# Optimization experiments

Hardware: AMD Instinct MI355X
Metric: run time of the kernel (lower is better)

Reference implementation:

```python
import math
import jax, jax.numpy as jnp
from jax import lax

D_MODEL = 2048
BATCH = 1
SEQ = 16384
DEPTH = 4

HEAD_DIM = 128
N_HEADS_A = D_MODEL // HEAD_DIM
N_HEADS_B = D_MODEL // HEAD_DIM
N_KV_GROUPS = 4
HEADS_PER_GROUP = N_HEADS_B // N_KV_GROUPS
D_FF = 4 * D_MODEL
N_A_LAYERS = DEPTH // 2
N_B_LAYERS = DEPTH - N_A_LAYERS
Q_BLOCK = 128
CMP_BLOCK = 32
CMP_STRIDE = 16
CMP_HIDDEN = 256
SEL_BLOCK = 64
N_SELECTED = 16
SEL_RATIO = SEL_BLOCK // CMP_STRIDE
WINDOW = 512
N_BUCKETS = 32
REL_MAX_DIST = 2048
ALPHA = (2.0 * DEPTH) ** 0.25
BETA = (8.0 * DEPTH) ** -0.25
LN_EPS = 1e-5
FORCED_SCORE = 1e4
NEG_BIG = -1e30


def layer_norm(x, g, b):
    xf = x.astype(jnp.float32)
    mu = jnp.mean(xf, axis=-1, keepdims=True)
    var = jnp.mean(jnp.square(xf - mu), axis=-1, keepdims=True)
    y = (xf - mu) * lax.rsqrt(var + LN_EPS)
    return (y * g + b).astype(x.dtype)


def masked_softmax(logits, mask):
    logits = jnp.where(mask, logits, NEG_BIG)
    m = jnp.max(logits, axis=-1, keepdims=True)
    e = jnp.where(mask, jnp.exp(logits - m), 0.0)
    return e / jnp.maximum(jnp.sum(e, axis=-1, keepdims=True), 1e-30)


def rel_bucket(dist):
    n = jnp.maximum(dist, 0)
    exact = N_BUCKETS // 2
    nf = jnp.maximum(n, 1).astype(jnp.float32)
    large = exact + (jnp.log(nf / exact) / math.log(REL_MAX_DIST / exact) * (N_BUCKETS - exact)).astype(jnp.int32)
    large = jnp.minimum(large, N_BUCKETS - 1)
    return jnp.where(n < exact, n, large)


def sq_relu_mlp(x, w1, w2):
    return jnp.square(jax.nn.relu(x @ w1)) @ w2


def fox_attention(x, w_in, b_f, w_o):
    B, S, _ = x.shape
    H, dh = N_HEADS_A, HEAD_DIM
    proj = x @ w_in
    q = proj[..., :H * dh].reshape(B, S, H, dh).transpose(0, 2, 1, 3) * (dh ** -0.5)
    k = proj[..., H * dh:2 * H * dh].reshape(B, S, H, dh).transpose(0, 2, 1, 3)
    v = proj[..., 2 * H * dh:3 * H * dh].reshape(B, S, H, dh).transpose(0, 2, 1, 3)
    log_f = jax.nn.log_sigmoid((proj[..., 3 * H * dh:] + b_f).astype(jnp.float32))
    cum = jnp.cumsum(log_f, axis=1).transpose(0, 2, 1)
    key_pos = jnp.arange(S)

    def block(i):
        t0 = i * Q_BLOCK
        t = t0 + jnp.arange(Q_BLOCK)
        qb = lax.dynamic_slice_in_dim(q, t0, Q_BLOCK, axis=2)
        cb = lax.dynamic_slice_in_dim(cum, t0, Q_BLOCK, axis=2)
        logits = jnp.einsum('bhqd,bhkd->bhqk', qb, k).astype(jnp.float32) + (cb[..., :, None] - cum[..., None, :])
        p = masked_softmax(logits, key_pos[None, :] <= t[:, None])
        o = jnp.einsum('bhqk,bhkd->bqhd', p.astype(v.dtype), v)
        return o.reshape(B, Q_BLOCK, H * dh)

    out = lax.map(block, jnp.arange(S // Q_BLOCK))
    out = out.transpose(1, 0, 2, 3).reshape(B, S, H * dh)
    return out @ w_o


def compress_blocks(kv_raw, pos, w1, w2):
    B, G, S, dh = kv_raw.shape
    chunks = kv_raw.reshape(B, G, S // CMP_STRIDE, CMP_STRIDE, dh)
    blocks = jnp.concatenate([chunks[:, :, :-1], chunks[:, :, 1:]], axis=3) + pos
    flat = blocks.reshape(B, G, blocks.shape[2], CMP_BLOCK * dh)
    return jax.nn.gelu(flat @ w1) @ w2


def shared_kv(h, kv_w, cmp_pos_k, cmp_pos_v, cmp_k_w1, cmp_k_w2, cmp_v_w1, cmp_v_w2):
    B, S, _ = h.shape
    kv = (h @ kv_w).reshape(B, S, 6, N_KV_GROUPS, HEAD_DIM).transpose(2, 0, 3, 1, 4)
    k_cmp = compress_blocks(kv[0], cmp_pos_k, cmp_k_w1, cmp_k_w2)
    v_cmp = compress_blocks(kv[1], cmp_pos_v, cmp_v_w1, cmp_v_w2)
    return k_cmp, v_cmp, kv[2], kv[3], kv[4], kv[5]


def nsa_attention(x, w_in, w_o, rel_bias, k_cmp, v_cmp, k_sel, v_sel, k_win, v_win):
    B, S, _ = x.shape
    H, G, R, dh = N_HEADS_B, N_KV_GROUPS, HEADS_PER_GROUP, HEAD_DIM
    proj = x @ w_in
    q = proj[..., :H * dh].reshape(B, S, G, R, dh).transpose(0, 2, 3, 1, 4) * (dh ** -0.5)
    gates = jax.nn.sigmoid(proj[..., H * dh:].astype(jnp.float32)).reshape(B, S, H, 3).astype(x.dtype)
    n_cmp = k_cmp.shape[2]
    n_sel_blocks = S // SEL_BLOCK
    n_top = min(N_SELECTED, n_sel_blocks)
    table = rel_bias.T.reshape(G, R, N_BUCKETS)
    cmp_end = jnp.arange(n_cmp) * CMP_STRIDE + CMP_BLOCK - 1
    k_win_p = jnp.pad(k_win, ((0, 0), (0, 0), (WINDOW, 0), (0, 0)))
    v_win_p = jnp.pad(v_win, ((0, 0), (0, 0), (WINDOW, 0), (0, 0)))
    b_idx = jnp.arange(B)[:, None, None, None]
    g_idx = jnp.arange(G)[:, None, None, None][None]
    g_idx = g_idx.reshape(1, G, 1, 1)
    gi = jnp.arange(G).reshape(1, G, 1, 1, 1)
    ri = jnp.arange(R).reshape(1, 1, R, 1, 1)
    j_blk = jnp.arange(n_sel_blocks)

    def block(i):
        t0 = i * Q_BLOCK
        t = t0 + jnp.arange(Q_BLOCK)
        qb = lax.dynamic_slice_in_dim(q, t0, Q_BLOCK, axis=3)
        d_c = t[:, None] - cmp_end[None, :]
        lg = jnp.einsum('bgrqd,bgnd->bgrqn', qb, k_cmp).astype(jnp.float32) + table[:, :, rel_bucket(d_c)]
        p_cmp = masked_softmax(lg, d_c >= 0)
        o_cmp = jnp.einsum('bgrqn,bgnd->bgrqd', p_cmp.astype(v_cmp.dtype), v_cmp)
        imp = jnp.pad(jnp.sum(p_cmp, axis=2), ((0, 0), (0, 0), (0, 0), (1, 1)))
        imp_sel = imp[..., :-1].reshape(B, G, Q_BLOCK, n_sel_blocks, SEL_RATIO).sum(-1) + imp[..., SEL_RATIO::SEL_RATIO]
        blk_t = t // SEL_BLOCK
        forced = (j_blk[None, :] == 0) | (j_blk[None, :] == blk_t[:, None]) | (j_blk[None, :] == blk_t[:, None] - 1)
        valid = j_blk[None, :] <= blk_t[:, None]
        score = jnp.where(forced, FORCED_SCORE, jnp.where(valid, imp_sel, -1.0))
        _, top = lax.top_k(score, n_top)
        tok = (top[..., None] * SEL_BLOCK + jnp.arange(SEL_BLOCK)).reshape(B, G, Q_BLOCK, n_top * SEL_BLOCK)
        ks = k_sel[b_idx, g_idx, tok]
        vs = v_sel[b_idx, g_idx, tok]
        d_s = t[:, None] - tok
        lg = jnp.einsum('bgrqd,bgqld->bgrql', qb, ks).astype(jnp.float32) + table[gi, ri, rel_bucket(d_s)[:, :, None]]
        p = masked_softmax(lg, (d_s >= 0)[:, :, None])
        o_sel = jnp.einsum('bgrql,bgqld->bgrqd', p.astype(vs.dtype), vs)
        kw = lax.dynamic_slice_in_dim(k_win_p, t0, WINDOW + Q_BLOCK, axis=2)
        vw = lax.dynamic_slice_in_dim(v_win_p, t0, WINDOW + Q_BLOCK, axis=2)
        s = t0 - WINDOW + jnp.arange(WINDOW + Q_BLOCK)
        d_w = t[:, None] - s[None, :]
        mask_w = (s[None, :] >= 0) & (d_w >= 0) & (d_w < WINDOW)
        lg = jnp.einsum('bgrqd,bgkd->bgrqk', qb, kw).astype(jnp.float32) + table[:, :, rel_bucket(d_w)]
        p = masked_softmax(lg, mask_w)
        o_win = jnp.einsum('bgrqk,bgkd->bgrqd', p.astype(vw.dtype), vw)
        to_bqhd = lambda o: o.transpose(0, 3, 1, 2, 4).reshape(B, Q_BLOCK, H, dh)
        g = lax.dynamic_slice_in_dim(gates, t0, Q_BLOCK, axis=1)
        out = g[..., 0:1] * to_bqhd(o_cmp) + g[..., 1:2] * to_bqhd(o_sel) + g[..., 2:3] * to_bqhd(o_win)
        return out.reshape(B, Q_BLOCK, H * dh)

    out = lax.map(block, jnp.arange(S // Q_BLOCK))
    out = out.transpose(1, 0, 2, 3).reshape(B, S, H * dh)
    return out @ w_o


def setup_inputs(seed: int = 0) -> dict:
    key = jax.random.key(seed)
    ks = jax.random.split(key, 24)
    D, dh, G = D_MODEL, HEAD_DIM, N_KV_GROUPS
    nrm = lambda k, shape, scale: jax.random.normal(k, shape, jnp.float32) * scale
    x = nrm(ks[0], (BATCH, SEQ, D), 1.0)
    fox_w_in = jnp.concatenate([
        nrm(ks[1], (N_A_LAYERS, D, 2 * N_HEADS_A * dh), D ** -0.5),
        nrm(ks[2], (N_A_LAYERS, D, N_HEADS_A * dh), BETA * D ** -0.5),
        nrm(ks[3], (N_A_LAYERS, D, N_HEADS_A), D ** -0.5),
    ], axis=-1)
    fox_b_f = 2.0 + nrm(ks[4], (N_A_LAYERS, N_HEADS_A), 1.0)
    fox_w_o = nrm(ks[5], (N_A_LAYERS, D, D), BETA * D ** -0.5)
    nsa_w_in = nrm(ks[6], (N_B_LAYERS, D, N_HEADS_B * dh + 3 * N_HEADS_B), D ** -0.5)
    nsa_w_o = nrm(ks[7], (N_B_LAYERS, D, D), BETA * D ** -0.5)
    slot_scale = jnp.array([1.0, BETA, 1.0, BETA, 1.0, BETA], jnp.float32)[None, :, None]
    kv_w = (nrm(ks[8], (D, 6, G * dh), D ** -0.5) * slot_scale).reshape(D, 6 * G * dh)
    cmp_pos_k = nrm(ks[9], (CMP_BLOCK, dh), 0.1)
    cmp_pos_v = nrm(ks[10], (CMP_BLOCK, dh), 0.1)
    cmp_k_w1 = nrm(ks[11], (CMP_BLOCK * dh, CMP_HIDDEN), (CMP_BLOCK * dh) ** -0.5)
    cmp_k_w2 = nrm(ks[12], (CMP_HIDDEN, dh), CMP_HIDDEN ** -0.5)
    cmp_v_w1 = nrm(ks[13], (CMP_BLOCK * dh, CMP_HIDDEN), (CMP_BLOCK * dh) ** -0.5)
    cmp_v_w2 = nrm(ks[14], (CMP_HIDDEN, dh), CMP_HIDDEN ** -0.5)
    rel_bias = nrm(ks[15], (N_BUCKETS, N_HEADS_B), 0.5)
    mlp_w1 = nrm(ks[16], (DEPTH, D, D_FF), D ** -0.5)
    mlp_w2 = nrm(ks[17], (DEPTH, D_FF, D), BETA * D_FF ** -0.5)
    ln1_g = 1.0 + nrm(ks[18], (DEPTH, D), 0.02)
    ln1_b = nrm(ks[19], (DEPTH, D), 0.02)
    ln2_g = 1.0 + nrm(ks[20], (DEPTH, D), 0.02)
    ln2_b = nrm(ks[21], (DEPTH, D), 0.02)
    return {"x": x, "fox_w_in": fox_w_in, "fox_b_f": fox_b_f, "fox_w_o": fox_w_o,
            "nsa_w_in": nsa_w_in, "nsa_w_o": nsa_w_o, "kv_w": kv_w,
            "cmp_pos_k": cmp_pos_k, "cmp_pos_v": cmp_pos_v,
            "cmp_k_w1": cmp_k_w1, "cmp_k_w2": cmp_k_w2, "cmp_v_w1": cmp_v_w1, "cmp_v_w2": cmp_v_w2,
            "rel_bias": rel_bias, "mlp_w1": mlp_w1, "mlp_w2": mlp_w2,
            "ln1_g": ln1_g, "ln1_b": ln1_b, "ln2_g": ln2_g, "ln2_b": ln2_b}


def reference(x, fox_w_in, fox_b_f, fox_w_o, nsa_w_in, nsa_w_o, kv_w,
              cmp_pos_k, cmp_pos_v, cmp_k_w1, cmp_k_w2, cmp_v_w1, cmp_v_w2,
              rel_bias, mlp_w1, mlp_w2, ln1_g, ln1_b, ln2_g, ln2_b):
    h = x
    kv = None
    for layer in range(DEPTH):
        if layer < N_A_LAYERS:
            mix = fox_attention(h, fox_w_in[layer], fox_b_f[layer], fox_w_o[layer])
        else:
            b = layer - N_A_LAYERS
            mix = nsa_attention(h, nsa_w_in[b], nsa_w_o[b], rel_bias, *kv)
        h = layer_norm(ALPHA * h + mix, ln1_g[layer], ln1_b[layer])
        h = layer_norm(ALPHA * h + sq_relu_mlp(h, mlp_w1[layer], mlp_w2[layer]), ln2_g[layer], ln2_b[layer])
        if layer == N_A_LAYERS - 1:
            kv = shared_kv(h, kv_w, cmp_pos_k, cmp_pos_v, cmp_k_w1, cmp_k_w2, cmp_v_w1, cmp_v_w2)
    return h
```

## Files before the change

### kernel.hip

```cpp
#include <hip/hip_runtime.h>
#include <hip/hip_cooperative_groups.h>
#include <hip/hip_fp16.h>
#include <cstdio>
#include <cstdint>
namespace cg = cooperative_groups;
namespace pg8 {
#define PG8_LAS __attribute__((address_space(3)))
typedef unsigned short bf16_t;
typedef short bf16x8 __attribute__((ext_vector_type(8)));
typedef float f32x4 __attribute__((ext_vector_type(4)));
typedef unsigned u32x4 __attribute__((ext_vector_type(4)));
constexpr int BM = 256, BK = 64, HALF = 128, HTB = HALF * BK * 2  , STAGE_BYTES = 8 * HTB, NXCD = 8, WGM = 8;

__host__ __device__ __forceinline__ int lds_byte(int r, int c) { const int st = (r >> 4) * 2 + (c >> 5), rr = r & 15, cc = c & 31, ob = rr * 64 + cc * 2; return st * 1024 + (ob ^ (((ob >> 9) & 1) << 5)); }
__host__ __device__ __forceinline__ void stage_rc(int b, int& R, int& C) { const int st = b / 1024, sb = b % 1024, swz = sb ^ (((sb >> 9) & 1) << 5); R = (st >> 1) * 16 + swz / 64; C = (st & 1) * 32 + (swz % 64) / 2; }
__host__ __device__ __forceinline__ int perm32(int rho) { const int n = rho >> 4, i = rho & 15; return 8 * (i >> 2) + 4 * n + (i & 3); }

struct Unit { int pm, pn; };
struct Gemm { const bf16_t* A; const bf16_t* Bt; int M, N, K, lda; };

struct StaticOrder {
    int nM, nN, nwg, G, c;
    __host__ __device__ void init(int M, int N, int G_, int c_) { nM = M / BM; nN = N / BM; nwg = nM * nN; G = G_; c = c_; }
    __host__ __device__ bool next(int i, Unit& u) const {
// ... 103 lines not shown
#undef PG8_SA
#undef PG8_SB
#undef PG8_STAGE
#undef PG8_LDA
#undef PG8_LDB
#undef PG8_MMA
#undef PG8_WAIT_V
#undef PG8_WAIT_L
#undef PG8_BAR
#undef PG8_SCHED
}
}

#define LAS __attribute__((address_space(3)))
using pg8::bf16_t; using pg8::bf16x8; using pg8::f32x4; using pg8::u32x4; using pg8::Unit; using pg8::cvt_pk_bf16;
typedef short s16x4 __attribute__((ext_vector_type(4)));
typedef float f32x16 __attribute__((ext_vector_type(16)));
typedef unsigned u32x2 __attribute__((ext_vector_type(2)));

constexpr int S_ = 16384, DM = 2048, FF = 8192, NH = 16, DH = 128, NG = 4;
constexpr int NFOX = 6400, NNSA = 2304, NKV = 3072;
constexpr float ALPHA_ = 1.6817928305074292f;
constexpr float QSCALE = 0.08838834764831845f;
constexpr float L2E = 1.4426950408889634f;
constexpr float LN_EPS_ = 1e-5f;

constexpr size_t MiB = 1u << 20;
constexpr size_t WS_WFOXIN = 0;
constexpr size_t WS_WFOXO  = 50 * MiB;
constexpr size_t WS_WNSAIN = 66 * MiB;
constexpr size_t WS_WNSAO  = 84 * MiB;
constexpr size_t WS_WKV    = 100 * MiB;
constexpr size_t WS_W1     = 112 * MiB;
constexpr size_t WS_W2     = 240 * MiB;
constexpr size_t WS_WC1    = 368 * MiB;
constexpr size_t WS_HBF    = 372 * MiB;
constexpr size_t WS_PRE    = 436 * MiB;
constexpr size_t WS_A      = 564 * MiB;
constexpr size_t WS_KV     = 820 * MiB;
constexpr size_t WS_RAWK   = 916 * MiB;
constexpr size_t WS_RAWV   = 933 * MiB;
constexpr size_t WS_VT     = 950 * MiB;
constexpr size_t WS_CH     = 966 * MiB;
constexpr size_t WS_KC     = 970 * MiB;
constexpr size_t WS_VC     = 971 * MiB;
constexpr size_t WS_CUM    = 972 * MiB;
constexpr size_t WS_FLOG   = 973 * MiB;
constexpr size_t WS_GATE   = 974 * MiB;
constexpr size_t WS_LUT    = 977 * MiB;
constexpr size_t WS_CBP    = 977 * MiB + 256 * 1024;
constexpr size_t WS_CB     = 977 * MiB + 512 * 1024;
constexpr size_t WS_NRM    = 977 * MiB + 768 * 1024;
constexpr size_t WS_KF     = 978 * MiB;
constexpr size_t WS_END    = 994 * MiB;

constexpr int SHM_K = 16384, SHM_V = 16384;
constexpr int L_V = 0, L_K = 32768, L_WS = 65536, L_CK = 65536 + 2048, L_LUT = 69632, L_END = 69632 + 32768;
constexpr int LDS_BYTES = 147456;

__device__ __forceinline__ u32x4 pack8bf(f32x4 a, f32x4 b) { u32x4 w; w.x = cvt_pk_bf16(a[0], a[1]); w.y = cvt_pk_bf16(a[2], a[3]); w.z = cvt_pk_bf16(b[0], b[1]); w.w = cvt_pk_bf16(b[2], b[3]); return w; }
__device__ __forceinline__ float log_sigmoid_f(float x) { return fminf(x, 0.f) - log1pf(__expf(-fabsf(x))); }
__device__ __forceinline__ float sigmoid_f(float x) { return 1.f / (1.f + __expf(-x)); }
__device__ __forceinline__ float gelu_tanh_f(float x) { const float u = 0.7978845608028654f * (x + 0.044715f * x * x * x); const float t = 1.f - 2.f / (__expf(2.f * u) + 1.f); return 0.5f * x * (1.f + t); }

struct EpiFoxQKV {
    static constexpr bool PERM = true, AFTER_DRAIN = false;
    bf16_t* q; float* flog; const float* bfg;
    __device__ __forceinline__ void operator()(const f32x4 (&acc)[2][2][4][2], const Unit& u, int wr, int wc, int fr, int fq) const {
        const int row0 = u.pm * 256 + wr * 64 + fr; const int colt = u.pn * 256;
        if (colt < 6144) {
            const int t = colt >> 11; bf16_t* base = q + (size_t)t * ((size_t)S_ * DM); const float sc = t == 0 ? QSCALE : 1.f;
            const int c0 = colt - t * 2048 + wc * 32 + 8 * fq;
#pragma unroll
            for (int ai = 0; ai < 2; ++ai)
#pragma unroll
                for (int m = 0; m < 4; ++m) { bf16_t* rowp = base + (size_t)(row0 + ai * 128 + m * 16) * DM + c0;
#pragma unroll
                    for (int bj = 0; bj < 2; ++bj) *(u32x4*)(rowp + bj * 128) = pack8bf(acc[ai][bj][m][0] * sc, acc[ai][bj][m][1] * sc); }
        } else if (wc == 0 && fq < 2) {
            float bb[8];
#pragma unroll
            for (int e = 0; e < 8; ++e) bb[e] = bfg[8 * fq + e];
#pragma unroll
            for (int ai = 0; ai < 2; ++ai)
#pragma unroll
                for (int m = 0; m < 4; ++m) { float* rowp = flog + (size_t)(row0 + ai * 128 + m * 16) * 16 + 8 * fq;
                    f32x4 a = acc[ai][0][m][0], b = acc[ai][0][m][1], oa, ob;
#pragma unroll
                    for (int e = 0; e < 4; ++e) { oa[e] = log_sigmoid_f(a[e] + bb[e]); ob[e] = log_sigmoid_f(b[e] + bb[4 + e]); }
                    *(f32x4*)rowp = oa; *(f32x4*)(rowp + 4) = ob; }
        }
    }
};
struct EpiNsaQ {
    static constexpr bool PERM = true, AFTER_DRAIN = false;
    bf16_t* q; float* gates;
    __device__ __forceinline__ void operator()(const f32x4 (&acc)[2][2][4][2], const Unit& u, int wr, int wc, int fr, int fq) const {
        const int row0 = u.pm * 256 + wr * 64 + fr; const int colt = u.pn * 256;
        if (colt < 2048) {
            const int c0 = colt + wc * 32 + 8 * fq;
#pragma unroll
            for (int ai = 0; ai < 2; ++ai)
#pragma unroll
                for (int m = 0; m < 4; ++m) { bf16_t* rowp = q + (size_t)(row0 + ai * 128 + m * 16) * DM + c0;
#pragma unroll
                    for (int bj = 0; bj < 2; ++bj) *(u32x4*)(rowp + bj * 128) = pack8bf(acc[ai][bj][m][0] * QSCALE, acc[ai][bj][m][1] * QSCALE); }
        } else { const int c0 = wc * 32 + 8 * fq;
// ... 36 lines not shown
                for (int bj = 0; bj < 2; ++bj) { f32x4 a = acc[ai][bj][m][0], b = acc[ai][bj][m][1];
#pragma unroll
                    for (int e = 0; e < 4; ++e) { a[e] = fmaxf(a[e], 0.f); a[e] *= a[e]; b[e] = fmaxf(b[e], 0.f); b[e] *= b[e]; }
                    *(u32x4*)(rowp + bj * 128) = pack8bf(a, b); } }
    }
};
__device__ __forceinline__ int vt_pos(int ko) { return ((ko & 15) >> 2) * 8 + ((ko >> 4) << 2) + (ko & 3); }
struct EpiKV {
    static constexpr bool PERM = true, AFTER_DRAIN = false;
    bf16_t* kv; bf16_t* rawk; bf16_t* rawv; bf16_t* vt; bf16_t* kf;
    __device__ __forceinline__ void operator()(const f32x4 (&acc)[2][2][4][2], const Unit& u, int wr, int wc, int fr, int fq) const {
        const int row0 = u.pm * 256 + wr * 64 + fr;
#pragma unroll
        for (int bj = 0; bj < 2; ++bj) {
            const int cg_ = u.pn * 256 + bj * 128; const int slot = cg_ >> 9, g = (cg_ & 511) >> 7; const int d0 = wc * 32 + 8 * fq;
#pragma unroll
            for (int ai = 0; ai < 2; ++ai)
#pragma unroll
                for (int m = 0; m < 4; ++m) { const int row = row0 + ai * 128 + m * 16; const f32x4 a = acc[ai][bj][m][0], b = acc[ai][bj][m][1];
                    if (slot < 2) { bf16_t* dst = (slot == 0 ? rawk : rawv) + ((size_t)g * S_ + row) * 128 + d0; *(u32x4*)dst = pack8bf(a, b); }
                    else if (slot == 2) { const int blk = row >> 6, kin = row & 63;
                        *(u32x4*)(kf + ((size_t)((g * 256 + blk) * 16 + (kin >> 4) * 4 + wc)) * 512 + (fq * 16 + (kin & 15)) * 8) = pack8bf(a, b); }
                    else if (slot == 3) { const u32x4 w = pack8bf(a, b); const int blk = row >> 6, kin = row & 63, pos = vt_pos(kin & 31);
                        bf16_t* dst = vt + ((size_t)((g * 256 + blk) * 16 + (wc * 2 + (fq >> 1)) * 2 + (kin >> 5))) * 512 + ((pos >> 3) * 16 + (fq & 1) * 8) * 8 + (pos & 7);
                        dst[0] = (bf16_t)(w.x & 0xffffu); dst[8] = (bf16_t)(w.x >> 16); dst[16] = (bf16_t)(w.y & 0xffffu); dst[24] = (bf16_t)(w.y >> 16);
                        dst[32] = (bf16_t)(w.z & 0xffffu); dst[40] = (bf16_t)(w.z >> 16); dst[48] = (bf16_t)(w.w & 0xffffu); dst[56] = (bf16_t)(w.w >> 16); }
                    else { *(u32x4*)(kv + (size_t)row * NKV + cg_ + d0) = pack8bf(a, b); } }
        }
    }
};
struct EpiCmp1 {
    static constexpr bool PERM = true, AFTER_DRAIN = false;
    bf16_t* O; const float* bias;
    __device__ __forceinline__ void operator()(const f32x4 (&acc)[2][2][4][2], const Unit& u, int wr, int wc, int fr, int fq) const {
        const int row0 = u.pm * 256 + wr * 64 + fr; const int c0 = wc * 32 + 8 * fq;
#pragma unroll
        for (int bj = 0; bj < 2; ++bj) { const f32x4 b0 = *(const f32x4*)(bias + c0 + bj * 128), b1 = *(const f32x4*)(bias + c0 + bj * 128 + 4);
#pragma unroll
            for (int ai = 0; ai < 2; ++ai)
#pragma unroll
                for (int m = 0; m < 4; ++m) { f32x4 a = acc[ai][bj][m][0] + b0, b = acc[ai][bj][m][1] + b1;
#pragma unroll
                    for (int e = 0; e < 4; ++e) { a[e] = gelu_tanh_f(a[e]); b[e] = gelu_tanh_f(b[e]); }
                    *(u32x4*)(O + (size_t)(row0 + ai * 128 + m * 16) * 256 + c0 + bj * 128) = pack8bf(a, b); } }
    }
};

__device__ __forceinline__ unsigned f2bf(float f) { unsigned u = __builtin_bit_cast(unsigned, f); return (u + 0x7fffu + ((u >> 16) & 1u)) >> 16; }
__device__ __forceinline__ unsigned pk2(float lo, float hi) { return f2bf(lo) | (f2bf(hi) << 16); }
__device__ __forceinline__ float wave_sum(float v) {
#pragma unroll
    for (int o = 1; o < 64; o <<= 1) v += __shfl_xor(v, o);
    return v;
}
__device__ __forceinline__ float wave_max(float v) {
#pragma unroll
    for (int o = 1; o < 64; o <<= 1) v = fmaxf(v, __shfl_xor(v, o));
    return v;
}
__device__ __forceinline__ void transpose_item(const float* W, int K, int ld, int ncols, bf16_t* WT, LAS float* scr, int item, int lane) {
    const int nblk = ncols / 32, kb = item / nblk, nb = item % nblk, k0 = 64 * kb, n0 = 32 * nb;
#pragma unroll 8
    for (int i = 0; i < 32; ++i) { const int kk = 2 * i + (lane >> 5); scr[kk * 33 + (lane & 31)] = W[(size_t)(k0 + kk) * ld + n0 + (lane & 31)]; }
    asm volatile("s_waitcnt lgkmcnt(0)" ::: "memory");
    const int c = lane & 7;
#pragma unroll
    for (int j = 0; j < 4; ++j) { const int n = (lane >> 3) + 8 * j; const LAS float* s = scr + (8 * c) * 33 + n;
        u32x4 o; o.x = pk2(s[0 * 33], s[1 * 33]); o.y = pk2(s[2 * 33], s[3 * 33]); o.z = pk2(s[4 * 33], s[5 * 33]); o.w = pk2(s[6 * 33], s[7 * 33]);
        *(u32x4*)(WT + (size_t)(n0 + n) * K + k0 + 8 * c) = o; }
    asm volatile("s_waitcnt lgkmcnt(0)" ::: "memory");
}
__device__ __forceinline__ int rel_bucket_dev(int n) {
    if (n < 16) return n;
    int lg = 16 + (int)(__logf((float)n / 16.0f) / 4.852030263919617f * 16.0f);
    return lg > 31 ? 31 : lg;
}

struct Params { const float* in[20]; float* out; unsigned char* ws; };
typedef const Params __attribute__((address_space(4)))* KP;
#define KARGS() ({ KP q_ = (KP)__builtin_amdgcn_kernarg_segment_ptr(); asm volatile("" : "+s"(q_)); q_; })
enum { I_X = 0, I_FOXWIN, I_FOXBF, I_FOXWO, I_NSAWIN, I_NSAWO, I_KVW, I_POSK, I_POSV, I_CK1, I_CK2, I_CV1, I_CV2, I_RELB, I_W1, I_W2, I_LN1G, I_LN1B, I_LN2G, I_LN2B };

__device__ __forceinline__ void prologue(KP p, LAS unsigned char* lds) {
    int tid_ = threadIdx.x; asm volatile("" : "+v"(tid_));
    const int tid = tid_, lane = tid & 63, wave = tid >> 6;
    const int gw = blockIdx.x * 8 + wave, NGW = gridDim.x * 8;
    LAS float* scr = (LAS float*)(lds + wave * 16384);
    unsigned char* ws = p->ws;
    long base = 0;
#define TR(src, K, ld, ncols, dst) do { const long n_ = (long)((K) / 64) * ((ncols) / 32); \
        for (long it = gw; it < n_; it += NGW) transpose_item((src), (K), (ld), (ncols), (dst), scr, (int)it, lane); } while (0)
    for (int L = 0; L < 2; ++L) {
        TR(p->in[I_FOXWIN] + (size_t)L * DM * 6160, DM, 6160, 6144, (bf16_t*)(ws + WS_WFOXIN) + (size_t)L * NFOX * DM);
        TR(p->in[I_FOXWO] + (size_t)L * DM * DM, DM, DM, DM, (bf16_t*)(ws + WS_WFOXO) + (size_t)L * DM * DM);
        TR(p->in[I_NSAWIN] + (size_t)L * DM * 2096, DM, 2096, 2048, (bf16_t*)(ws + WS_WNSAIN) + (size_t)L * NNSA * DM);
        TR(p->in[I_NSAWO] + (size_t)L * DM * DM, DM, DM, DM, (bf16_t*)(ws + WS_WNSAO) + (size_t)L * DM * DM);
    }
    TR(p->in[I_KVW], DM, NKV, NKV, (bf16_t*)(ws + WS_WKV));
    for (int L = 0; L < 4; ++L) {
        TR(p->in[I_W1] + (size_t)L * DM * FF, DM, FF, FF, (bf16_t*)(ws + WS_W1) + (size_t)L * FF * DM);
        TR(p->in[I_W2] + (size_t)L * FF * DM, FF, DM, DM, (bf16_t*)(ws + WS_W2) + (size_t)L * DM * FF);
    }
    TR(p->in[I_CK1], 4096, 256, 256, (bf16_t*)(ws + WS_WC1));
    TR(p->in[I_CV1], 4096, 256, 256, (bf16_t*)(ws + WS_WC1) + (size_t)256 * 4096);
#undef TR
    (void)base;
// ... 314 lines not shown
    int g_loaded = -1;
    for (int it = blockIdx.x; it < 1024; it += gridDim.x) {
        const int g = it & 3, tile = 2 * (it >> 3) + ((it >> 2) & 1);
        if (g != g_loaded) {
            __syncthreads();
            for (int i = tid; i < 4 * 2048; i += 512) lut[i] = lutg[g * 4 * 2048 + i];
            __syncthreads();
            g_loaded = g;
        }
        {
            const int t0 = tile * 64;
            {
                const int r = wid & 3, th = wid >> 2, h = g * 4 + r;
                int tid_ = threadIdx.x; asm volatile("" : "+v"(tid_));
                const int lane = tid_ & 63, r32 = lane & 31, hi = lane >> 5;
                const int t_w0 = t0 + 32 * th, t_lane = t_w0 + r32;
                bf16x8 qr[8];
#pragma unroll
                for (int d0 = 0; d0 < 8; ++d0) qr[d0] = *(const bf16x8*)(Q + (size_t)t_lane * DM + h * 128 + d0 * 16 + hi * 8);
                const float g0 = gates[(size_t)t_lane * 48 + h * 3 + 0], g2 = gates[(size_t)t_lane * 48 + h * 3 + 2];
                FL a; a.K = kc + (size_t)g * 1024 * 128; a.V = vc + (size_t)g * 1024 * 128; a.kstride = 128; a.vstride = 128; a.j_lo = 0; a.j_hi = (t0 / 16 + 2) / 64 + 1;
                a.cum = nullptr; a.cq = 0.f; a.t_lane = t_lane; a.t_w0 = t_w0; a.lut = lut + r * 2048; a.imp = imp + ((size_t)h * S_ + t_lane) * 256;
                float m = -1e30f, l = 0.f; f32x16 o[4];
#pragma unroll
                for (int d_ = 0; d_ < 4; ++d_)
#pragma unroll
                    for (int rr = 0; rr < 16; ++rr) o[d_][rr] = 0.f;
                flash_loop<1>(lds, a, qr, m, l, o, 0.f);
                const float inv_l = l > 0.f ? 1.f / l : 0.f;
                flash_loop<2>(lds, a, qr, m, l, o, inv_l);
                float* Pw = partial + (size_t)t_w0 * DM + h * 128;
                int lo_ = 4 * hi * DM + r32; asm volatile("" : "+v"(lo_));
                if (hi == 0) li_l[r32] = g0; asm volatile("s_waitcnt lgkmcnt(0)" ::: "memory");
#pragma unroll
                for (int rr = 0; rr < 16; ++rr) { const int orow = crow(rr, hi); const float f = li_l[orow];
#pragma unroll
                    for (int d0 = 0; d0 < 4; ++d0) Pw[lo_ + ((rr & 3) + 8 * (rr >> 2)) * DM + d0 * 32] = o[d0][rr] * f; }
                a.K = kv + 4 * 512 + g * 128; a.V = kv + 5 * 512 + g * 128; a.kstride = NKV; a.vstride = NKV; a.j_lo = tile >= 8 ? tile - 8 : 0; a.j_hi = tile + 1;
                m = -1e30f; l = 0.f;
#pragma unroll
                for (int d_ = 0; d_ < 4; ++d_)
#pragma unroll
                    for (int rr = 0; rr < 16; ++rr) o[d_][rr] = 0.f;
                flash_loop<3>(lds, a, qr, m, l, o, 0.f);
                asm volatile("s_waitcnt lgkmcnt(0)" ::: "memory");
                int lo2_ = 4 * hi * DM + r32; asm volatile("" : "+v"(lo2_));
                if (hi == 0) li_l[r32] = g2 * (l > 0.f ? 1.f / l : 0.f); asm volatile("s_waitcnt lgkmcnt(0)" ::: "memory");
#pragma unroll
                for (int rr = 0; rr < 16; ++rr) { const int orow = crow(rr, hi); const float f = li_l[orow];
#pragma unroll
                    for (int d0 = 0; d0 < 4; ++d0) { float* pp = Pw + (lo2_ + ((rr & 3) + 8 * (rr >> 2)) * DM + d0 * 32); *pp = *pp + o[d0][rr] * f; } }
            }
            __syncthreads();
            {
#pragma nounroll
                for (int tt = 0; tt < 8; ++tt) {
                    int tid_ = threadIdx.x; asm volatile("" : "+v"(tid_));
                    const int lane = tid_ & 63;
                    const int n = lane & 15, kq = lane >> 4, hn = n & 3; const bool hv = n < 4;
                    const LAS float* lutn = lut + hn * 2048;
                    const int t = t0 + 8 * wid + tt; const int blk = tile;
                    float sc[4] = {0.f, 0.f, 0.f, 0.f};
#pragma unroll
                    for (int r = 0; r < 4; ++r) { const u32x2 raw = *(const u32x2*)(imp + ((size_t)(g * 4 + r) * S_ + t) * 256 + lane * 4);
                        sc[0] += __half2float(__ushort_as_half((unsigned short)(raw.x & 0xffffu))); sc[1] += __half2float(__ushort_as_half((unsigned short)(raw.x >> 16)));
                        sc[2] += __half2float(__ushort_as_half((unsigned short)(raw.y & 0xffffu))); sc[3] += __half2float(__ushort_as_half((unsigned short)(raw.y >> 16))); }
#pragma unroll
                    for (int e = 0; e < 4; ++e) { const int j = lane * 4 + e; const bool forced = (j == 0) | (j == blk) | (j == blk - 1);
                        sc[e] = forced ? 1e4f : (j <= blk ? sc[e] : -1.f); }
                    int mysel = -1;
#pragma nounroll
                    for (int k = 0; k < 16; ++k) {
                        float bv = sc[0]; int be = 0;
#pragma unroll
                        for (int e = 1; e < 4; ++e) if (sc[e] > bv) { bv = sc[e]; be = e; }
                        const float wmax = wave_max(bv);
                        if (wmax < 0.f) break;
                        const unsigned long long msk = __ballot(bv == wmax);
                        const int src = __ffsll((long long)msk) - 1;
                        const int jw = __shfl(lane * 4 + be, src);
                        if (lane == k) mysel = jw;
                        if (lane == src) {
#pragma unroll
                            for (int e = 0; e < 4; ++e) if (be == e) sc[e] = -2.f; }
                    }
                    bf16x8 qb[4];
#pragma unroll
                    for (int ks = 0; ks < 4; ++ks) { qb[ks] = *(const bf16x8*)(Q + (size_t)t * DM + (g * 4 + hn) * 128 + 32 * ks + kq * 8);
                        if (!hv) qb[ks] = (bf16x8){0, 0, 0, 0, 0, 0, 0, 0}; }
                    float m = -1e30f, l = 0.f; f32x4 o[8];
#pragma unroll
                    for (int d_ = 0; d_ < 8; ++d_) o[d_] = (f32x4){0.f, 0.f, 0.f, 0.f};
                    const int nsel = __builtin_popcountll(__ballot(mysel >= 0));
                    bf16x8 kf[16], vf[16];
                    const bf16_t* Kg = kfr + (size_t)g * 256 * 8192 + lane * 8;
                    const bf16_t* Vg = vt + (size_t)g * 256 * 8192 + lane * 8;
                    int sb = __builtin_amdgcn_readfirstlane(__shfl(mysel, 0));
                    { const bf16_t* Kp = Kg + (size_t)sb * 8192;
#pragma unroll
                      for (int f = 0; f < 16; ++f) kf[f] = *(const bf16x8*)(Kp + f * 512); }
#pragma nounroll
                    for (int b = 0; b < nsel; ++b) {
                        const int sbn = __builtin_amdgcn_readfirstlane(__shfl(mysel, b + 1 < nsel ? b + 1 : b));
                        { const bf16_t* Vp = Vg + (size_t)sb * 8192;
#pragma unroll
                          for (int f = 0; f < 16; ++f) vf[f] = *(const bf16x8*)(Vp + f * 512); }
                        SBAR();
                        f32x4 s[4];
#pragma unroll
                        for (int sub = 0; sub < 4; ++sub) { s[sub] = (f32x4){0.f, 0.f, 0.f, 0.f};
#pragma unroll
                            for (int ks = 0; ks < 4; ++ks) s[sub] = __builtin_amdgcn_mfma_f32_16x16x32_bf16(kf[sub * 4 + ks], qb[ks], s[sub], 0, 0, 0); }
                        SBAR();
                        { const bf16_t* Kp = Kg + (size_t)sbn * 8192;
#pragma unroll
                          for (int f = 0; f < 16; ++f) kf[f] = *(const bf16x8*)(Kp + f * 512); }
                        SBAR();
                        const int dq = t - sb * 64 - 4 * kq; float pmax = NEG;
#pragma unroll
                        for (int sub = 0; sub < 4; ++sub)
#pragma unroll
                            for (int i = 0; i < 4; ++i) { const int d = dq - 16 * sub - i; const unsigned idx = (unsigned)d < 2047u ? (unsigned)d : 2047u;
                                const float v = d >= 0 ? s[sub][i] + lutn[idx] : NEG; s[sub][i] = v; pmax = fmaxf(pmax, v); }
                        pmax = fmaxf(pmax, __shfl_xor(pmax, 16)); pmax = fmaxf(pmax, __shfl_xor(pmax, 32));
                        const float mn = fmaxf(m, pmax); const float alpha = __builtin_amdgcn_exp2f((m - mn) * L2E); m = mn;
                        const float mnL = -mn * L2E; float ps = 0.f;
#pragma unroll
                        for (int sub = 0; sub < 4; ++sub)
#pragma unroll
                            for (int i = 0; i < 4; ++i) { s[sub][i] = __builtin_amdgcn_exp2f(fmaf(s[sub][i], L2E, mnL)); ps += s[sub][i]; }
                        ps += __shfl_xor(ps, 16); ps += __shfl_xor(ps, 32);
                        l = l * alpha + ps;
#pragma unroll
                        for (int d_ = 0; d_ < 8; ++d_) o[d_] = o[d_] * alpha;
                        bf16x8 pb[2];
                        { const u32x4 w0 = pack8bf(s[0], s[1]), w1 = pack8bf(s[2], s[3]); pb[0] = *reinterpret_cast<const bf16x8*>(&w0); pb[1] = *reinterpret_cast<const bf16x8*>(&w1); }
                        SBAR();
#pragma unroll
                        for (int d_ = 0; d_ < 8; ++d_)
#pragma unroll
                            for (int s2 = 0; s2 < 2; ++s2) o[d_] = __builtin_amdgcn_mfma_f32_16x16x32_bf16(vf[d_ * 2 + s2], pb[s2], o[d_], 0, 0, 0);
                        sb = sbn;
                    }
                    const float g1 = gates[(size_t)t * 48 + (g * 4 + hn) * 3 + 1];
                    const float f = g1 * (l > 0.f ? 1.f / l : 0.f);
                    if (hv) {
#pragma unroll
                        for (int d_ = 0; d_ < 8; ++d_) { const size_t off = (size_t)t * DM + (g * 4 + n) * 128 + 16 * d_ + 4 * kq;
                            const f32x4 pp = *(const f32x4*)(partial + off); const f32x4 r4 = pp + o[d_] * f;
                            u32x2 w; w.x = cvt_pk_bf16(r4[0], r4[1]); w.y = cvt_pk_bf16(r4[2], r4[3]); *(u32x2*)(attn + off) = w; }
                    }
                }
            }
        }
    }
}

#define RUN_GEMM(EpiT, epi, Aptr, Btptr, Mv, Nv, Kv, ldav, cidx) do { const pg8::Gemm g_{(Aptr), (Btptr), (Mv), (Nv), (Kv), (ldav)}; pg8::StaticOrder so_; so_.init((Mv), (Nv), (int)gridDim.x, (cidx)); \
        pg8::gemm_phase<EpiT, pg8::StaticOrder, true, true>(lds, g_, so_, (epi)); } while (0)

__global__ void __launch_bounds__(512, 2) mega_fwd(Params p_unused) {
    extern __shared__ __attribute__((aligned(16))) unsigned char lds_raw[];
    LAS unsigned char* lds = (LAS unsigned char*)lds_raw;
    cg::grid_group grid = cg::this_grid();
    const size_t SD = (size_t)S_ * DM;
#define WSP(off) (KARGS()->ws + (off))
    prologue(KARGS(), lds);
    grid.sync();
#pragma nounroll
    for (int L = 0; L < 4; ++L) {
        const int bid = (int)blockIdx.x, G = (int)gridDim.x;
        if (L < 2) {
            { KP p = KARGS(); unsigned char* ws = p->ws; bf16_t* A0 = (bf16_t*)(ws + WS_A);
              EpiFoxQKV E{A0, (float*)(ws + WS_FLOG), p->in[I_FOXBF] + L * 16};
              RUN_GEMM(EpiFoxQKV, E, (const bf16_t*)(ws + WS_HBF), (const bf16_t*)(ws + WS_WFOXIN) + (size_t)L * NFOX * DM, S_, NFOX, DM, DM, bid); }
            grid.sync();
            scan_phase(KARGS(), lds, L == 0, L);
            grid.sync();
            fox_attn_phase(KARGS(), lds, L);
            grid.sync();
        } else {
            if (L == 2) {
                { KP p = KARGS(); unsigned char* ws = p->ws;
                  EpiKV E{(bf16_t*)(ws + WS_KV), (bf16_t*)(ws + WS_RAWK), (bf16_t*)(ws + WS_RAWV), (bf16_t*)(ws + WS_VT), (bf16_t*)(ws + WS_KF)};
                  RUN_GEMM(EpiKV, E, (const bf16_t*)(ws + WS_HBF), (const bf16_t*)(ws + WS_WKV), S_, NKV, DM, DM, bid); }
                grid.sync();
#pragma nounroll
                for (int mat = 0; mat < 2; ++mat) { KP p = KARGS(); unsigned char* ws = p->ws;
                    EpiCmp1 E{(bf16_t*)(ws + WS_CH) + (size_t)mat * 4096 * 256, (const float*)(ws + WS_CB) + mat * 256};
                    RUN_GEMM(EpiCmp1, E, (const bf16_t*)(ws + (mat ? WS_RAWV : WS_RAWK)), (const bf16_t*)(ws + WS_WC1) + (size_t)mat * 256 * 4096, 4096, 256, 4096, 2048, (bid + G - 16 * mat) % G);
                }
                grid.sync();
                cmp2_phase(KARGS());
                grid.sync();
            }
            { KP p = KARGS(); unsigned char* ws = p->ws;
              EpiNsaQ E{(bf16_t*)(ws + WS_A), (float*)(ws + WS_GATE)};
              RUN_GEMM(EpiNsaQ, E, (const bf16_t*)(ws + WS_HBF), (const bf16_t*)(ws + WS_WNSAIN) + (size_t)(L - 2) * NNSA * DM, S_, NNSA, DM, DM, bid); }
            grid.sync();
            nsa_attn_phase(KARGS(), lds);
            grid.sync();
        }
        { KP p = KARGS(); unsigned char* ws = p->ws; bf16_t* A0 = (bf16_t*)(ws + WS_A);
          const float* hres = L == 0 ? p->in[I_X] : p->out;
          const bf16_t* attn = L < 2 ? A0 + 3 * SD : A0 + SD;
          const bf16_t* wo = L < 2 ? (const bf16_t*)(ws + WS_WFOXO) + (size_t)L * DM * DM : (const bf16_t*)(ws + WS_WNSAO) + (size_t)(L - 2) * DM * DM;
          EpiRes E{hres, (float*)(ws + WS_PRE)}; RUN_GEMM(EpiRes, E, attn, wo, S_, DM, DM, DM, bid); }
        grid.sync();
        { KP p = KARGS(); ln_phase((const float*)(p->ws + WS_PRE), p->in[I_LN1G] + L * DM, p->in[I_LN1B] + L * DM, p->out, (bf16_t*)(p->ws + WS_HBF)); }
        grid.sync();
        { KP p = KARGS(); unsigned char* ws = p->ws;
          EpiRelu2 E{(bf16_t*)(ws + WS_A)}; RUN_GEMM(EpiRelu2, E, (const bf16_t*)(ws + WS_HBF), (const bf16_t*)(ws + WS_W1) + (size_t)L * FF * DM, S_, FF, DM, DM, bid); }
        grid.sync();
        { KP p = KARGS(); unsigned char* ws = p->ws;
          EpiRes E{p->out, (float*)(ws + WS_PRE)}; RUN_GEMM(EpiRes, E, (const bf16_t*)(ws + WS_A), (const bf16_t*)(ws + WS_W2) + (size_t)L * DM * FF, S_, DM, FF, FF, bid); }
        grid.sync();
        { KP p = KARGS(); ln_phase((const float*)(p->ws + WS_PRE), p->in[I_LN2G] + L * DM, p->in[I_LN2B] + L * DM, p->out, (bf16_t*)(p->ws + WS_HBF)); }
        grid.sync();
    }
}

extern "C" void kernel_launch(void* const* d_in, const int* in_sizes, int n_in, void* d_out, int out_size, void* d_ws, size_t ws_size, hipStream_t stream) {
    static int grid = 0;
    if (grid == 0) {
        if (n_in != 20 || out_size != S_ * DM || ws_size < WS_END) { fprintf(stderr, "kernel_launch: unexpected shapes (n_in %d out %d ws %zu)\n", n_in, out_size, ws_size); grid = -1; return; }
        int dev = 0, cus = 0, per_cu = 0;
        (void)hipGetDevice(&dev); (void)hipDeviceGetAttribute(&cus, hipDeviceAttributeMultiprocessorCount, dev);
        if (hipFuncSetAttribute((const void*)mega_fwd, hipFuncAttributeMaxDynamicSharedMemorySize, LDS_BYTES) != hipSuccess) fprintf(stderr, "kernel_launch: hipFuncSetAttribute failed\n");
        if (hipOccupancyMaxActiveBlocksPerMultiprocessor(&per_cu, (const void*)mega_fwd, 512, LDS_BYTES) != hipSuccess || per_cu < 1) per_cu = 1;
        (void)hipGetLastError();
        if (cus <= 0) cus = 256;
        grid = cus * per_cu;
    }
    if (grid < 0) return;
    Params p{};
    for (int i = 0; i < 20; ++i) p.in[i] = (const float*)d_in[i];
    p.out = (float*)d_out; p.ws = (unsigned char*)d_ws;
    void* args[] = {&p};
    hipError_t e = hipLaunchCooperativeKernel((const void*)mega_fwd, dim3(grid), dim3(512), args, LDS_BYTES, stream);
    if (e != hipSuccess) fprintf(stderr, "kernel_launch: cooperative launch failed: %s (grid %d)\n", hipGetErrorString(e), grid);
}
```

Before: 12.43 ms.

## Add hierarchical XCD grid barrier, LDS-staged forced blocks, and DPP max in NSA selection

Replaces cooperative grid.sync with a custom two-level barrier that counts blocks per XCD before a single top-level rendezvous, to cut grid-wide sync latency; the barrier state is zeroed with a memset before each launch. In NSA selected attention, the always-chosen blocks (first, previous, current) are staged into LDS cooperatively, their K/V fragments are read from LDS, and the loop skips the softmax rescale when the running max barely changes, with the row-sum reduction moved after the loop. The wave max now uses DPP plus readlane, and a shuffle becomes readlane. The barrier includes timeout escape paths that could silently break synchronisation, and it adds memset overhead.

```diff
diff --git a/kernel.hip b/kernel.hip
--- a/kernel.hip
+++ b/kernel.hip
@@ -179,7 +179,8 @@
 constexpr size_t WS_CB     = 977 * MiB + 512 * 1024;
 constexpr size_t WS_NRM    = 977 * MiB + 768 * 1024;
 constexpr size_t WS_KF     = 978 * MiB;
-constexpr size_t WS_END    = 994 * MiB;
+constexpr size_t WS_BAR    = 994 * MiB;
+constexpr size_t WS_END    = 995 * MiB;
 
 constexpr int SHM_K = 16384, SHM_V = 16384;
 constexpr int L_V = 0, L_K = 32768, L_WS = 65536, L_CK = 65536 + 2048, L_LUT = 69632, L_END = 69632 + 32768;
@@ -322,6 +323,13 @@
 #pragma unroll
     for (int o = 1; o < 64; o <<= 1) v += __shfl_xor(v, o);
     return v;
+}
+template <int CTRL> __device__ __forceinline__ float dppf(float v) { return __uint_as_float((unsigned)__builtin_amdgcn_update_dpp(0, (int)__float_as_uint(v), CTRL, 0xF, 0xF, true)); }
+__device__ __forceinline__ float wave_max_fast(float v) {
+    v = fmaxf(v, dppf<0xB1>(v)); v = fmaxf(v, dppf<0x4E>(v)); v = fmaxf(v, dppf<0x141>(v)); v = fmaxf(v, dppf<0x140>(v));
+    const float a = __uint_as_float((unsigned)__builtin_amdgcn_readlane((int)__float_as_uint(v), 0)), b = __uint_as_float((unsigned)__builtin_amdgcn_readlane((int)__float_as_uint(v), 16));
+    const float c = __uint_as_float((unsigned)__builtin_amdgcn_readlane((int)__float_as_uint(v), 32)), d = __uint_as_float((unsigned)__builtin_amdgcn_readlane((int)__float_as_uint(v), 48));
+    return fmaxf(fmaxf(a, b), fmaxf(c, d));
 }
 __device__ __forceinline__ float wave_max(float v) {
 #pragma unroll
@@ -742,6 +750,19 @@
                     for (int d0 = 0; d0 < 4; ++d0) { float* pp = Pw + (lo2_ + ((rr & 3) + 8 * (rr >> 2)) * DM + d0 * 32); *pp = *pp + o[d0][rr] * f; } }
             }
             __syncthreads();
+            const int nf = tile >= 2 ? 3 : tile + 1;
+            {
+                int tid_ = threadIdx.x; asm volatile("" : "+v"(tid_));
+#pragma nounroll
+                for (int s_ = 0; s_ < nf; ++s_) { const int id = s_ == 0 ? 0 : (s_ == nf - 1 ? tile : tile - 1); const int base = s_ == 0 ? 0 : (s_ == 1 ? 32768 : L_END);
+                    const u32x4* ks_ = (const u32x4*)(kfr + ((size_t)g * 256 + id) * 8192); const u32x4* vs_ = (const u32x4*)(vt + ((size_t)g * 256 + id) * 8192);
+                    u32x4 tk[2], tv[2];
+#pragma unroll
+                    for (int i = 0; i < 2; ++i) { tk[i] = ks_[tid_ + 512 * i]; tv[i] = vs_[tid_ + 512 * i]; }
+#pragma unroll
+                    for (int i = 0; i < 2; ++i) { *(LAS u32x4*)(lds + base + (tid_ + 512 * i) * 16) = tk[i]; *(LAS u32x4*)(lds + base + 16384 + (tid_ + 512 * i) * 16) = tv[i]; } }
+            }
+            __syncthreads();
             {
 #pragma nounroll
                 for (int tt = 0; tt < 8; ++tt) {
@@ -764,11 +785,11 @@
                         float bv = sc[0]; int be = 0;
 #pragma unroll
                         for (int e = 1; e < 4; ++e) if (sc[e] > bv) { bv = sc[e]; be = e; }
-                        const float wmax = wave_max(bv);
+                        const float wmax = wave_max_fast(bv);
                         if (wmax < 0.f) break;
                         const unsigned long long msk = __ballot(bv == wmax);
                         const int src = __ffsll((long long)msk) - 1;
-                        const int jw = __shfl(lane * 4 + be, src);
+                        const int jw = __builtin_amdgcn_readlane(lane * 4 + be, src);
                         if (lane == k) mysel = jw;
                         if (lane == src) {
 #pragma unroll
@@ -785,53 +806,55 @@
                     bf16x8 kf[16], vf[16];
                     const bf16_t* Kg = kfr + (size_t)g * 256 * 8192 + lane * 8;
                     const bf16_t* Vg = vt + (size_t)g * 256 * 8192 + lane * 8;
-                    int sb = __builtin_amdgcn_readfirstlane(__shfl(mysel, 0));
+#define SEL_QK() f32x4 s[4]; _Pragma("unroll") for (int sub = 0; sub < 4; ++sub) { s[sub] = (f32x4){0.f, 0.f, 0.f, 0.f}; \
+                            _Pragma("unroll") for (int ks = 0; ks < 4; ++ks) s[sub] = __builtin_amdgcn_mfma_f32_16x16x32_bf16(kf[sub * 4 + ks], qb[ks], s[sub], 0, 0, 0); }
+#define SEL_SM_PV(sb_) { const int dq = t - (sb_) * 64 - 4 * kq; float pmax = NEG; \
+                        _Pragma("unroll") for (int sub = 0; sub < 4; ++sub) _Pragma("unroll") for (int i = 0; i < 4; ++i) { const int d = dq - 16 * sub - i; const unsigned idx = (unsigned)d < 2047u ? (unsigned)d : 2047u; \
+                                const float v = d >= 0 ? s[sub][i] + lutn[idx] : NEG; s[sub][i] = v; pmax = fmaxf(pmax, v); } \
+                        if (!__all(pmax <= m + 8.f)) {     \
+                            pmax = fmaxf(pmax, __shfl_xor(pmax, 16)); pmax = fmaxf(pmax, __shfl_xor(pmax, 32)); \
+                            const float mn = fmaxf(m, pmax); const float alpha = __builtin_amdgcn_exp2f((m - mn) * L2E); m = mn; l *= alpha; \
+                            _Pragma("unroll") for (int d_ = 0; d_ < 8; ++d_) o[d_] = o[d_] * alpha; } \
+                        const float mnL = -m * L2E; float ps = 0.f; \
+                        _Pragma("unroll") for (int sub = 0; sub < 4; ++sub) _Pragma("unroll") for (int i = 0; i < 4; ++i) { s[sub][i] = __builtin_amdgcn_exp2f(fmaf(s[sub][i], L2E, mnL)); ps += s[sub][i]; } \
+                        l += ps; \
+                        bf16x8 pb[2]; { const u32x4 w0 = pack8bf(s[0], s[1]), w1 = pack8bf(s[2], s[3]); pb[0] = *reinterpret_cast<const bf16x8*>(&w0); pb[1] = *reinterpret_cast<const bf16x8*>(&w1); } \
+                        SBAR(); \
+                        _Pragma("unroll") for (int d_ = 0; d_ < 8; ++d_) _Pragma("unroll") for (int s2 = 0; s2 < 2; ++s2) o[d_] = __builtin_amdgcn_mfma_f32_16x16x32_bf16(vf[d_ * 2 + s2], pb[s2], o[d_], 0, 0, 0); }
+#pragma nounroll
+                    for (int b = 0; b < nf; ++b) {
+                        const int sb = b == 0 ? 0 : (b == nf - 1 ? tile : tile - 1);
+                        const LAS unsigned char* fb = lds + (b == 0 ? 0 : (b == 1 ? 32768 : L_END)) + lane * 16;
+#pragma unroll
+                        for (int f = 0; f < 16; ++f) { kf[f] = *(const LAS bf16x8*)(fb + f * 1024); vf[f] = *(const LAS bf16x8*)(fb + 16384 + f * 1024); }
+                        SEL_QK();
+                        SEL_SM_PV(sb);
+                    }
+                    if (nsel > nf) {
+                    int sb = __builtin_amdgcn_readfirstlane(__shfl(mysel, nf));
                     { const bf16_t* Kp = Kg + (size_t)sb * 8192;
 #pragma unroll
                       for (int f = 0; f < 16; ++f) kf[f] = *(const bf16x8*)(Kp + f * 512); }
 #pragma nounroll
-                    for (int b = 0; b < nsel; ++b) {
+                    for (int b = nf; b < nsel; ++b) {
                         const int sbn = __builtin_amdgcn_readfirstlane(__shfl(mysel, b + 1 < nsel ? b + 1 : b));
                         { const bf16_t* Vp = Vg + (size_t)sb * 8192;
 #pragma unroll
                           for (int f = 0; f < 16; ++f) vf[f] = *(const bf16x8*)(Vp + f * 512); }
                         SBAR();
-                        f32x4 s[4];
-#pragma unroll
-                        for (int sub = 0; sub < 4; ++sub) { s[sub] = (f32x4){0.f, 0.f, 0.f, 0.f};
-#pragma unroll
-                            for (int ks = 0; ks < 4; ++ks) s[sub] = __builtin_amdgcn_mfma_f32_16x16x32_bf16(kf[sub * 4 + ks], qb[ks], s[sub], 0, 0, 0); }
+                        SEL_QK();
                         SBAR();
                         { const bf16_t* Kp = Kg + (size_t)sbn * 8192;
 #pragma unroll
                           for (int f = 0; f < 16; ++f) kf[f] = *(const bf16x8*)(Kp + f * 512); }
                         SBAR();
-                        const int dq = t - sb * 64 - 4 * kq; float pmax = NEG;
-#pragma unroll
-                        for (int sub = 0; sub < 4; ++sub)
-#pragma unroll
-                            for (int i = 0; i < 4; ++i) { const int d = dq - 16 * sub - i; const unsigned idx = (unsigned)d < 2047u ? (unsigned)d : 2047u;
-                                const float v = d >= 0 ? s[sub][i] + lutn[idx] : NEG; s[sub][i] = v; pmax = fmaxf(pmax, v); }
-                        pmax = fmaxf(pmax, __shfl_xor(pmax, 16)); pmax = fmaxf(pmax, __shfl_xor(pmax, 32));
-                        const float mn = fmaxf(m, pmax); const float alpha = __builtin_amdgcn_exp2f((m - mn) * L2E); m = mn;
-                        const float mnL = -mn * L2E; float ps = 0.f;
-#pragma unroll
-                        for (int sub = 0; sub < 4; ++sub)
-#pragma unroll
-                            for (int i = 0; i < 4; ++i) { s[sub][i] = __builtin_amdgcn_exp2f(fmaf(s[sub][i], L2E, mnL)); ps += s[sub][i]; }
-                        ps += __shfl_xor(ps, 16); ps += __shfl_xor(ps, 32);
-                        l = l * alpha + ps;
-#pragma unroll
-                        for (int d_ = 0; d_ < 8; ++d_) o[d_] = o[d_] * alpha;
-                        bf16x8 pb[2];
-                        { const u32x4 w0 = pack8bf(s[0], s[1]), w1 = pack8bf(s[2], s[3]); pb[0] = *reinterpret_cast<const bf16x8*>(&w0); pb[1] = *reinterpret_cast<const bf16x8*>(&w1); }
-                        SBAR();
-#pragma unroll
-                        for (int d_ = 0; d_ < 8; ++d_)
-#pragma unroll
-                            for (int s2 = 0; s2 < 2; ++s2) o[d_] = __builtin_amdgcn_mfma_f32_16x16x32_bf16(vf[d_ * 2 + s2], pb[s2], o[d_], 0, 0, 0);
+                        SEL_SM_PV(sb);
                         sb = sbn;
                     }
+                    }
+#undef SEL_QK
+#undef SEL_SM_PV
+                    l += __shfl_xor(l, 16); l += __shfl_xor(l, 32);
                     const float g1 = gates[(size_t)t * 48 + (g * 4 + hn) * 3 + 1];
                     const float f = g1 * (l > 0.f ? 1.f / l : 0.f);
                     if (hv) {
@@ -846,6 +869,74 @@
     }
 }
 
+#define XB_TMO      128
+#define XB_XCNT(j)  (256  + 64 * (j))
+#define XB_XSUB(j)  (1280 + 64 * (j))
+#define XB_XGEN(j)  (2304 + 64 * (j))
+#define XB_TOP      3328
+#define XB_TOPGEN   3392
+#define XCD_BAR_WORDS 3456
+#define XB_SPIN_CAP (1u << 18)
+__device__ __forceinline__ unsigned xb_ld(unsigned* p)              { return __hip_atomic_load(p, __ATOMIC_RELAXED, __HIP_MEMORY_SCOPE_AGENT); }
+__device__ __forceinline__ unsigned xb_add(unsigned* p, unsigned v) { return __hip_atomic_fetch_add(p, v, __ATOMIC_RELAXED, __HIP_MEMORY_SCOPE_AGENT); }
+__device__ __forceinline__ unsigned xb_xcc_id() { return (unsigned)__builtin_amdgcn_s_getreg((3 << 11) | 20) & 0xFu; }
+#define XB_SPIN(cond, bar) do { unsigned _sp = 0; while (cond) { __builtin_amdgcn_s_sleep(1); \
+    if ((++_sp & 255u) == 0u) { if (xb_ld(&(bar)[XB_TMO])) break; if (_sp > XB_SPIN_CAP) { atomicAdd(&(bar)[XB_TMO], 1u); break; } } } } while (0)
+
+struct XcdBarrier {
+    unsigned* bar; unsigned x;
+    volatile LAS unsigned* st;
+};
+
+__device__ __forceinline__ XcdBarrier xcd_barrier_post(unsigned* bar, volatile LAS unsigned* st) {
+    XcdBarrier b; b.bar = bar; b.x = xb_xcc_id(); b.st = st;
+    if (threadIdx.x == 0) (void)xb_add(&bar[XB_XCNT(b.x)], 1u);
+    return b;
+}
+__device__ __forceinline__ void xcd_barrier_complete(unsigned* bar, unsigned x, unsigned& nloc, unsigned& nx) {
+    const unsigned G = gridDim.x * gridDim.y * gridDim.z;
+    unsigned sum, cnt, mine, sp = 0u;
+    for (;;) {
+        sum = 0u; cnt = 0u; mine = 0u;
+#pragma unroll
+        for (unsigned j = 0; j < 16; ++j) { const unsigned c = xb_ld(&bar[XB_XCNT(j)]); sum += c; cnt += (c > 0u) ? 1u : 0u; mine = (j == x) ? c : mine; }
+        if (sum == G) break;
+        __builtin_amdgcn_s_sleep(1);
+        if ((++sp & 255u) == 0u) { if (xb_ld(&bar[XB_TMO])) break; if (sp > XB_SPIN_CAP) { atomicAdd(&bar[XB_TMO], 1u); break; } }
+    }
+    nloc = mine > 0u ? mine : 1u; nx = cnt > 0u ? cnt : 1u;
+}
+
+__device__ __forceinline__ void xcd_barrier(const XcdBarrier& b) {
+    asm volatile("s_waitcnt vmcnt(0)" ::: "memory");
+    __syncthreads();
+    if (threadIdx.x == 0) {
+        unsigned* bar = b.bar;
+        __builtin_amdgcn_s_waitcnt(0);
+        unsigned nloc = b.st[0], nx = b.st[1];
+        if (nloc == 0u) { xcd_barrier_complete(bar, b.x, nloc, nx); b.st[0] = nloc; b.st[1] = nx; }
+        const unsigned old = xb_add(&bar[XB_XSUB(b.x)], 1u);
+        const unsigned gen = old / nloc;
+        if (old + 1u == (gen + 1u) * nloc) {
+            __builtin_amdgcn_fence(__ATOMIC_RELEASE, "agent");
+            asm volatile("s_waitcnt vmcnt(0)" ::: "memory");
+            const unsigned og = xb_add(&bar[XB_TOP], 1u);
+            const unsigned tg = og / nx;
+            if (og + 1u == (tg + 1u) * nx) xb_add(&bar[XB_TOPGEN], 1u);
+            else XB_SPIN(xb_ld(&bar[XB_TOPGEN]) == tg, bar);
+            __builtin_amdgcn_fence(__ATOMIC_ACQUIRE, "agent");
+            xb_add(&bar[XB_XGEN(b.x)], 1u);
+            asm volatile("s_waitcnt vmcnt(0)" ::: "memory");
+        } else {
+            XB_SPIN(xb_ld(&bar[XB_XGEN(b.x)]) == gen, bar);
+            __builtin_amdgcn_fence(__ATOMIC_ACQUIRE, "agent");
+            asm volatile("s_waitcnt vmcnt(0)" ::: "memory");
+        }
+    }
+    __syncthreads();
+}
+
+
 #define RUN_GEMM(EpiT, epi, Aptr, Btptr, Mv, Nv, Kv, ldav, cidx) do { const pg8::Gemm g_{(Aptr), (Btptr), (Mv), (Nv), (Kv), (ldav)}; pg8::StaticOrder so_; so_.init((Mv), (Nv), (int)gridDim.x, (cidx)); \
         pg8::gemm_phase<EpiT, pg8::StaticOrder, true, true>(lds, g_, so_, (epi)); } while (0)
 
@@ -855,6 +946,11 @@
     cg::grid_group grid = cg::this_grid();
     const size_t SD = (size_t)S_ * DM;
 #define WSP(off) (KARGS()->ws + (off))
+    LAS unsigned* bst = (LAS unsigned*)(lds + LDS_BYTES - 16);
+    if (threadIdx.x < 4) bst[threadIdx.x] = 0u;
+    __syncthreads();
+    (void)xcd_barrier_post((unsigned*)(KARGS()->ws + WS_BAR), (volatile LAS unsigned*)bst);
+#define GSYNC() do { XcdBarrier b_; b_.bar = (unsigned*)(KARGS()->ws + WS_BAR); b_.x = xb_xcc_id(); b_.st = (volatile LAS unsigned*)bst; xcd_barrier(b_); } while (0)
     prologue(KARGS(), lds);
     grid.sync();
 #pragma nounroll
@@ -864,49 +960,49 @@
             { KP p = KARGS(); unsigned char* ws = p->ws; bf16_t* A0 = (bf16_t*)(ws + WS_A);
               EpiFoxQKV E{A0, (float*)(ws + WS_FLOG), p->in[I_FOXBF] + L * 16};
               RUN_GEMM(EpiFoxQKV, E, (const bf16_t*)(ws + WS_HBF), (const bf16_t*)(ws + WS_WFOXIN) + (size_t)L * NFOX * DM, S_, NFOX, DM, DM, bid); }
-            grid.sync();
+            GSYNC();
             scan_phase(KARGS(), lds, L == 0, L);
-            grid.sync();
+            GSYNC();
             fox_attn_phase(KARGS(), lds, L);
-            grid.sync();
+            GSYNC();
         } else {
             if (L == 2) {
                 { KP p = KARGS(); unsigned char* ws = p->ws;
                   EpiKV E{(bf16_t*)(ws + WS_KV), (bf16_t*)(ws + WS_RAWK), (bf16_t*)(ws + WS_RAWV), (bf16_t*)(ws + WS_VT), (bf16_t*)(ws + WS_KF)};
                   RUN_GEMM(EpiKV, E, (const bf16_t*)(ws + WS_HBF), (const bf16_t*)(ws + WS_WKV), S_, NKV, DM, DM, bid); }
-                grid.sync();
+                GSYNC();
 #pragma nounroll
                 for (int mat = 0; mat < 2; ++mat) { KP p = KARGS(); unsigned char* ws = p->ws;
                     EpiCmp1 E{(bf16_t*)(ws + WS_CH) + (size_t)mat * 4096 * 256, (const float*)(ws + WS_CB) + mat * 256};
                     RUN_GEMM(EpiCmp1, E, (const bf16_t*)(ws + (mat ? WS_RAWV : WS_RAWK)), (const bf16_t*)(ws + WS_WC1) + (size_t)mat * 256 * 4096, 4096, 256, 4096, 2048, (bid + G - 16 * mat) % G);
                 }
-                grid.sync();
+                GSYNC();
                 cmp2_phase(KARGS());
-                grid.sync();
+                GSYNC();
             }
             { KP p = KARGS(); unsigned char* ws = p->ws;
               EpiNsaQ E{(bf16_t*)(ws + WS_A), (float*)(ws + WS_GATE)};
               RUN_GEMM(EpiNsaQ, E, (const bf16_t*)(ws + WS_HBF), (const bf16_t*)(ws + WS_WNSAIN) + (size_t)(L - 2) * NNSA * DM, S_, NNSA, DM, DM, bid); }
-            grid.sync();
+            GSYNC();
             nsa_attn_phase(KARGS(), lds);
-            grid.sync();
+            GSYNC();
         }
         { KP p = KARGS(); unsigned char* ws = p->ws; bf16_t* A0 = (bf16_t*)(ws + WS_A);
           const float* hres = L == 0 ? p->in[I_X] : p->out;
           const bf16_t* attn = L < 2 ? A0 + 3 * SD : A0 + SD;
           const bf16_t* wo = L < 2 ? (const bf16_t*)(ws + WS_WFOXO) + (size_t)L * DM * DM : (const bf16_t*)(ws + WS_WNSAO) + (size_t)(L - 2) * DM * DM;
           EpiRes E{hres, (float*)(ws + WS_PRE)}; RUN_GEMM(EpiRes, E, attn, wo, S_, DM, DM, DM, bid); }
-        grid.sync();
+        GSYNC();
         { KP p = KARGS(); ln_phase((const float*)(p->ws + WS_PRE), p->in[I_LN1G] + L * DM, p->in[I_LN1B] + L * DM, p->out, (bf16_t*)(p->ws + WS_HBF)); }
-        grid.sync();
+        GSYNC();
         { KP p = KARGS(); unsigned char* ws = p->ws;
           EpiRelu2 E{(bf16_t*)(ws + WS_A)}; RUN_GEMM(EpiRelu2, E, (const bf16_t*)(ws + WS_HBF), (const bf16_t*)(ws + WS_W1) + (size_t)L * FF * DM, S_, FF, DM, DM, bid); }
-        grid.sync();
+        GSYNC();
         { KP p = KARGS(); unsigned char* ws = p->ws;
           EpiRes E{p->out, (float*)(ws + WS_PRE)}; RUN_GEMM(EpiRes, E, (const bf16_t*)(ws + WS_A), (const bf16_t*)(ws + WS_W2) + (size_t)L * DM * FF, S_, DM, FF, FF, bid); }
-        grid.sync();
+        GSYNC();
         { KP p = KARGS(); ln_phase((const float*)(p->ws + WS_PRE), p->in[I_LN2G] + L * DM, p->in[I_LN2B] + L * DM, p->out, (bf16_t*)(p->ws + WS_HBF)); }
-        grid.sync();
+        GSYNC();
     }
 }
 
@@ -926,6 +1022,7 @@
     Params p{};
     for (int i = 0; i < 20; ++i) p.in[i] = (const float*)d_in[i];
     p.out = (float*)d_out; p.ws = (unsigned char*)d_ws;
+    (void)hipMemsetAsync((unsigned char*)d_ws + WS_BAR, 0, 16384, stream);
     void* args[] = {&p};
     hipError_t e = hipLaunchCooperativeKernel((const void*)mega_fwd, dim3(grid), dim3(512), args, LDS_BYTES, stream);
     if (e != hipSuccess) fprintf(stderr, "kernel_launch: cooperative launch failed: %s (grid %d)\n", hipGetErrorString(e), grid);
```

New measurement: 11.45 ms. 1.09x faster.
